# Kernel optimization log

Hardware: AMD Instinct MI355X
Metric: run time of the kernel (lower is better)

Reference implementation:

```python
"""Hybrid diffusion / flow-matching backbone block: DEPTH=4 layers over latent tokens with an un-noised context prefix.

Even layers: one combined input projection split into two parallel head groups,
  (A) bidirectional RWKV-7 time mixing (8 heads x 64, vector-valued delta-rule state), and
  (B) multi-scale centred pooling (4 channel groups, windows 2/4/8/16, mean minus token),
  concatenated into one output projection.
Odd layers: short gated convolution mixer y = W_out(B * conv3(C * (W_in x))).
Every layer is followed by a gated MLP with a depthwise width-3 convolution before the activation.
Sandwich RMSNorm around every sub-layer, adaLN shift/scale/gate from SiLU(c) (latent) or SiLU(c_ctx) (context).
Context tokens share all layer weights, read only context; latent RWKV scans start from the
final context state of the same direction; convolutions / pooling treat context and latent separately.

Inputs: x (BATCH, SEQ, D_MODEL) latent tokens on a raster grid of width GRID_W; c (BATCH, D_MODEL);
ctx (BATCH, CTX_LEN, D_MODEL); c_ctx (D_MODEL,); per-layer weights stacked on a leading layer axis.
Output: latent stream (BATCH, SEQ, D_MODEL).
"""
import jax
import jax.numpy as jnp
from jax import lax

D_MODEL = 1024
BATCH = 8
SEQ = 4096
DEPTH = 4

GRID_W = 64
CTX_LEN = 256
HEAD_DIM = 64
N_RWKV_HEADS = 8
D_RWKV = N_RWKV_HEADS * HEAD_DIM
D_POOL = D_MODEL - D_RWKV
POOL_WINDOWS = (2, 4, 8, 16)
POOL_GROUP = D_POOL // len(POOL_WINDOWS)
D_DECAY_LORA = 32
D_AAA_LORA = 64
D_GATE_LORA = 96
D_RWKV_PROJ = 3 * D_RWKV + 2 * D_DECAY_LORA + 2 * D_AAA_LORA + D_GATE_LORA
D_EVEN_IN = D_RWKV_PROJ + D_POOL
D_FF = 2816
RMS_EPS = 1e-6
GN_EPS = 64e-5


def rmsnorm(x, g):
    xf = x.astype(jnp.float32)
    y = xf * lax.rsqrt(jnp.mean(xf * xf, axis=-1, keepdims=True) + RMS_EPS)
    return (y * g).astype(x.dtype)


def modulate(h, shift, scale):
    return h * (1.0 + scale) + shift


def neighbours(x, grid):
    n_rows, row_len = grid
    bsz, _, ch = x.shape
    xp = jnp.pad(x.reshape(bsz, n_rows, row_len, ch), ((0, 0), (0, 0), (1, 1), (0, 0)))
    return xp[:, :, :-2].reshape(x.shape), xp[:, :, 2:].reshape(x.shape)


def dwconv3(x, w, grid):
    prev, nxt = neighbours(x, grid)
    return prev * w[0] + x * w[1] + nxt * w[2]


def multiscale_pool(x, w_group, scale, grid):
    n_rows, row_len = grid
    bsz, _, ch = x.shape
    xr = x.reshape(bsz, n_rows, row_len, ch).astype(jnp.float32)
    cs = jnp.concatenate([jnp.zeros_like(xr[:, :, :1]), jnp.cumsum(xr, axis=2)], axis=2)
    pos = jnp.arange(row_len)
    outs = []
    for gi, win in enumerate(POOL_WINDOWS):
        sl = slice(gi * POOL_GROUP, (gi + 1) * POOL_GROUP)
        lo = jnp.clip(pos - win // 2, 0, row_len)
        hi = jnp.clip(pos + win // 2, 0, row_len)
        csg = cs[..., sl]
        mean = (jnp.take(csg, hi, axis=2) - jnp.take(csg, lo, axis=2)) / (hi - lo).astype(jnp.float32)[:, None]
        d = (mean - xr[..., sl]).astype(x.dtype)
        outs.append(jnp.einsum('brlc,cd->brld', d, w_group[gi]))
    return jnp.concatenate(outs, axis=-1).reshape(x.shape) * scale


def to_heads(t):
    return t.reshape(t.shape[:-1] + (N_RWKV_HEADS, HEAD_DIM))


def rwkv_inputs(pr, mu, w0, w_up, a0, a_up, g_up, k_k, k_a):
    bsz, seq, _ = pr.shape
    prev, nxt = neighbours(pr, (1, seq))
    pr = pr + mu[0] * (prev - pr) + mu[1] * (nxt - pr)
    o1, o2, o3 = D_RWKV, 2 * D_RWKV, 3 * D_RWKV
    o4 = o3 + 2 * D_DECAY_LORA
    o5 = o4 + 2 * D_AAA_LORA
    r, k, v = pr[..., :o1], pr[..., o1:o2], pr[..., o2:o3]
    lw = pr[..., o3:o4].reshape(bsz, seq, 2, D_DECAY_LORA)
    la = pr[..., o4:o5].reshape(bsz, seq, 2, D_AAA_LORA)
    lg = pr[..., o5:]
    w = w0 + jnp.einsum('bsdr,drc->bsdc', jnp.tanh(lw), w_up)
    w = -jax.nn.softplus(-w.astype(jnp.float32)) - 0.5
    decay = jnp.exp(-jnp.exp(w))
    a = jax.nn.sigmoid(a0 + jnp.einsum('bsdr,drc->bsdc', la, a_up))
    kk = to_heads((k * k_k).astype(jnp.float32))
    kk = kk * lax.rsqrt(jnp.maximum(jnp.sum(kk * kk, axis=-1, keepdims=True), 1e-24))
    kd = k[:, :, None, :] * (1.0 + (a - 1.0) * k_a)
    b = kk[:, :, None] * to_heads(a)
    g = jax.nn.sigmoid(lg) @ g_up
    return (to_heads(r), to_heads(v), kk, to_heads(decay), to_heads(kd), b, g)


def wkv_scan(state, r, v, kk, decay, kd, b, reverse):
    tm = lambda t: jnp.swapaxes(t.astype(jnp.float32), 0, 1)

    def step(S, inp):
        r_t, v_t, kk_t, w_t, k_t, b_t = inp
        sa = jnp.einsum('bhvk,bhk->bhv', S, kk_t)
        S = S * w_t[:, :, None, :] - sa[..., None] * b_t[:, :, None, :] + v_t[..., None] * k_t[:, :, None, :]
        return S, jnp.einsum('bhvk,bhk->bhv', S, r_t)

    state, ys = lax.scan(step, state, (tm(r), tm(v), tm(kk), tm(decay), tm(kd), tm(b)), reverse=reverse)
    return state, jnp.swapaxes(ys, 0, 1)


def rwkv_output(y, r, v, kd, r_k, gn_w, gn_b, g):
    bsz, seq = y.shape[:2]
    mean = jnp.mean(y, axis=-1, keepdims=True)
    yc = y - mean
    yn = yc * lax.rsqrt(jnp.mean(yc * yc, axis=-1, keepdims=True) + GN_EPS)
    yn = yn.reshape(bsz, seq, D_RWKV) * gn_w + gn_b
    coef = jnp.sum(r[:, :, None].astype(jnp.float32) * kd.astype(jnp.float32) * r_k, axis=(2, 4))
    bonus = (coef[..., None] * v).reshape(bsz, seq, D_RWKV)
    return ((yn + bonus) * g).astype(g.dtype)


def even_mixer(h, hc, lat_grid, ctx_grid, want_ctx, w_in, w_out, mu, w0, w_up, a0, a_up, g_up,
               k_k, k_a, r_k, gn_w, gn_b, pool_w, pool_scale):
    p = h @ w_in
    pc = hc @ w_in
    lat = rwkv_inputs(p[..., :D_RWKV_PROJ], mu, w0, w_up, a0, a_up, g_up, k_k, k_a)
    cx = rwkv_inputs(pc[..., :D_RWKV_PROJ], mu, w0, w_up, a0, a_up, g_up, k_k, k_a)
    zero = jnp.zeros((h.shape[0], N_RWKV_HEADS, HEAD_DIM, HEAD_DIM), jnp.float32)
    ys_l, ys_c = [], []
    for d in range(2):
        s_c, y_c = wkv_scan(zero, cx[0], cx[1], cx[2], cx[3][:, :, d], cx[4][:, :, d], cx[5][:, :, d], d == 1)
        _, y_l = wkv_scan(s_c, lat[0], lat[1], lat[2], lat[3][:, :, d], lat[4][:, :, d], lat[5][:, :, d], d == 1)
        ys_l.append(y_l)
        ys_c.append(y_c)

    def merge(inp, ys, pp, grid):
        r, v, _, _, kd, _, g = inp
        y_rwkv = rwkv_output(ys[0] + ys[1], r, v, kd, r_k, gn_w, gn_b, g)
        y_pool = multiscale_pool(pp[..., D_RWKV_PROJ:], pool_w, pool_scale, grid)
        return jnp.concatenate([y_rwkv, y_pool], axis=-1) @ w_out

    y = merge(lat, ys_l, p, lat_grid)
    y_ctx = merge(cx, ys_c, pc, ctx_grid) if want_ctx else None
    return y, y_ctx


def conv_mixer(h, w_in, conv_w, w_out, grid):
    p = h @ w_in
    bg, cg, u = jnp.split(p, 3, axis=-1)
    return (bg * dwconv3(cg * u, conv_w, grid)) @ w_out


def conv_ffn(h, w_up, conv_w, w_down, grid):
    p = h @ w_up
    return (jax.nn.silu(dwconv3(p[..., :D_FF], conv_w, grid)) * p[..., D_FF:]) @ w_down


def setup_inputs(seed: int = 0) -> dict:
    key = jax.random.key(seed)
    ks = iter(jax.random.split(key, 40))
    f32 = jnp.float32
    nrm = lambda shape, s: jax.random.normal(next(ks), shape, f32) * s
    uni = lambda shape, lo, hi: jax.random.uniform(next(ks), shape, f32, lo, hi)
    D = D_MODEL
    ne = (DEPTH + 1) // 2
    no = DEPTH // 2
    return {
        'x': nrm((BATCH, SEQ, D), 1.0),
        'c': nrm((BATCH, D), 1.0),
        'ctx': nrm((BATCH, CTX_LEN, D), 1.0),
        'c_ctx': nrm((D,), 1.0),
        'w_mod': nrm((DEPTH, D, 6 * D), D ** -0.5),
        'b_mod': nrm((DEPTH, 6 * D), 0.02),
        'norm_g': 1.0 + nrm((DEPTH, 4, D), 0.05),
        'ffn_w_up': nrm((DEPTH, D, 2 * D_FF), D ** -0.5),
        'ffn_conv': nrm((DEPTH, 3, D_FF), 3 ** -0.5),
        'ffn_w_down': nrm((DEPTH, D_FF, D), D_FF ** -0.5),
        'ev_w_in': nrm((ne, D, D_EVEN_IN), D ** -0.5),
        'ev_w_out': nrm((ne, D, D), D ** -0.5),
        'ev_mu': uni((ne, 2, D_RWKV_PROJ), 0.0, 0.5),
        'ev_w0': uni((ne, 2, D_RWKV), -4.0, 0.0),
        'ev_w_up': nrm((ne, 2, D_DECAY_LORA, D_RWKV), 0.5 * D_DECAY_LORA ** -0.5),
        'ev_a0': nrm((ne, 2, D_RWKV), 0.5),
        'ev_a_up': nrm((ne, 2, D_AAA_LORA, D_RWKV), D_AAA_LORA ** -0.5),
        'ev_g_up': nrm((ne, D_GATE_LORA, D_RWKV), D_GATE_LORA ** -0.5),
        'ev_k_k': 0.85 + nrm((ne, D_RWKV), 0.05),
        'ev_k_a': 1.0 + nrm((ne, D_RWKV), 0.05),
        'ev_r_k': nrm((ne, N_RWKV_HEADS, HEAD_DIM), 0.1),
        'ev_gn_w': 1.0 + nrm((ne, D_RWKV), 0.05),
        'ev_gn_b': nrm((ne, D_RWKV), 0.02),
        'ev_pool_w': nrm((ne, len(POOL_WINDOWS), POOL_GROUP, POOL_GROUP), POOL_GROUP ** -0.5),
        'ev_pool_scale': 1.0 + nrm((ne, D_POOL), 0.05),
        'od_w_in': nrm((no, D, 3 * D), D ** -0.5),
        'od_conv': nrm((no, 3, D), 3 ** -0.5),
        'od_w_out': nrm((no, D, D), D ** -0.5),
    }


def reference(x, c, ctx, c_ctx, w_mod, b_mod, norm_g, ffn_w_up, ffn_conv, ffn_w_down,
              ev_w_in, ev_w_out, ev_mu, ev_w0, ev_w_up, ev_a0, ev_a_up, ev_g_up, ev_k_k, ev_k_a,
              ev_r_k, ev_gn_w, ev_gn_b, ev_pool_w, ev_pool_scale, od_w_in, od_conv, od_w_out):
    rows = x.shape[1] // GRID_W
    lat_grid = (rows, GRID_W)
    ctx_grid = (1, ctx.shape[1])
    for layer in range(DEPTH):
        i = layer // 2
        even = layer % 2 == 0
        ctx_later = any(j % 2 == 0 for j in range(layer + 1, DEPTH))
        mod = [m[:, None, :] for m in jnp.split(jax.nn.silu(c) @ w_mod[layer] + b_mod[layer], 6, axis=-1)]
        gn = norm_g[layer]
        if even or ctx_later:
            mod_c = jnp.split(jax.nn.silu(c_ctx) @ w_mod[layer] + b_mod[layer], 6, axis=-1)
            hc = modulate(rmsnorm(ctx, gn[0]), mod_c[0], mod_c[1])
        h = modulate(rmsnorm(x, gn[0]), mod[0], mod[1])
        if even:
            y, y_ctx = even_mixer(h, hc, lat_grid, ctx_grid, ctx_later, ev_w_in[i], ev_w_out[i], ev_mu[i],
                                  ev_w0[i], ev_w_up[i], ev_a0[i], ev_a_up[i], ev_g_up[i], ev_k_k[i],
                                  ev_k_a[i], ev_r_k[i], ev_gn_w[i], ev_gn_b[i], ev_pool_w[i], ev_pool_scale[i])
        else:
            y = conv_mixer(h, od_w_in[i], od_conv[i], od_w_out[i], lat_grid)
            y_ctx = conv_mixer(hc, od_w_in[i], od_conv[i], od_w_out[i], ctx_grid) if ctx_later else None
        x = x + mod[2] * rmsnorm(y, gn[1])
        h = modulate(rmsnorm(x, gn[2]), mod[3], mod[4])
        x = x + mod[5] * rmsnorm(conv_ffn(h, ffn_w_up[layer], ffn_conv[layer], ffn_w_down[layer], lat_grid), gn[3])
        if ctx_later:
            ctx = ctx + mod_c[2] * rmsnorm(y_ctx, gn[1])
            hc = modulate(rmsnorm(ctx, gn[2]), mod_c[3], mod_c[4])
            ctx = ctx + mod_c[5] * rmsnorm(conv_ffn(hc, ffn_w_up[layer], ffn_conv[layer], ffn_w_down[layer], ctx_grid), gn[3])
    return x
```

## Files before the change

kernel.hip:

```cpp
#include <hip/hip_runtime.h>
#include <hip/hip_bf16.h>
#include <hip/hip_cooperative_groups.h>
#include <cstdio>
namespace cg = cooperative_groups;

typedef unsigned short u16;
typedef _Float16 h16;
using bf16x8 = __attribute__((ext_vector_type(8))) short;
using f32x4 = __attribute__((ext_vector_type(4))) float;
typedef float f2 __attribute__((ext_vector_type(2)));
using h16x4 = __attribute__((ext_vector_type(4))) _Float16;
using u16x4 = __attribute__((ext_vector_type(4))) unsigned short;
using u16x8 = __attribute__((ext_vector_type(8))) unsigned short;

#ifndef REP_MASK
#define REP_MASK 0
#endif
#ifndef COOP
#define COOP 1
#endif

constexpr int D = 1024, NB = 8, SEQ = 4096, CTX = 256, DEPTH = 4;
constexpr int ML = NB * SEQ;
constexpr int MC = NB * CTX;
constexpr int MT = ML + MC;
constexpr int DFF = 2816;
constexpr int NEV = 2336, NEVP = 2560, DPROJ = 1824;
constexpr int NTHR = 512, NWV = 8;
constexpr int LORA_K = 384, LORA_N = 2560;
constexpr float RMS_EPS = 1e-6f, GN_EPS = 64e-5f;

constexpr size_t SZ_FFNUP = 5632ull * 1024, SZ_FFNDN = 1024ull * 2816, SZ_EVIN = 2560ull * 1024, SZ_SQ = 1024ull * 1024,
                 SZ_LORA = 2560ull * 384, SZ_POOL = 512ull * 512, SZ_ODIN = 3072ull * 1024;
constexpr size_t OFF_FFNUP = 0;
constexpr size_t OFF_FFNDN = OFF_FFNUP + 4 * SZ_FFNUP;
constexpr size_t OFF_EVIN = OFF_FFNDN + 4 * SZ_FFNDN;
constexpr size_t OFF_EVOUT = OFF_EVIN + 2 * SZ_EVIN;
constexpr size_t OFF_LORA = OFF_EVOUT + 2 * SZ_SQ;
constexpr size_t OFF_POOL = OFF_LORA + 2 * SZ_LORA;
constexpr size_t OFF_ODIN = OFF_POOL + 2 * SZ_POOL;
constexpr size_t OFF_ODOUT = OFF_ODIN + 2 * SZ_ODIN;
constexpr size_t W_ELEMS = OFF_ODOUT + 2 * SZ_SQ;
constexpr size_t B_MOD = W_ELEMS * 2;
constexpr size_t B_XC = B_MOD + 4ull * 9 * 6144 * 4;
constexpr size_t B_KINV = B_XC + (size_t)MC * D * 4;
constexpr size_t B_ACT = B_KINV + (size_t)MT * 8 * 4;
constexpr size_t UU = (size_t)MT * 512 * 2;
#define ACT(p, u) ((p).ws + B_ACT + (size_t)(u) * UU)

struct Params {
  const float *x, *c, *ctx, *c_ctx, *w_mod, *b_mod, *norm_g, *ffn_w_up, *ffn_conv, *ffn_w_down,
      *ev_w_in, *ev_w_out, *ev_mu, *ev_w0, *ev_w_up, *ev_a0, *ev_a_up, *ev_g_up, *ev_k_k, *ev_k_a, *ev_r_k,
      *ev_gn_w, *ev_gn_b, *ev_pool_w, *ev_pool_scale, *od_w_in, *od_conv, *od_w_out;
  float* out;
  char* ws;
};

__device__ __forceinline__ u16 f2bf(float f) {
  unsigned u = __float_as_uint(f);
  u += 0x7fffu + ((u >> 16) & 1u);
  return (u16)(u >> 16);
}
__device__ __forceinline__ float bf2f(u16 h) { return __uint_as_float(((unsigned)h) << 16); }
__device__ __forceinline__ float sigmoidf_(float x) { return 1.f / (1.f + __expf(-x)); }
__device__ __forceinline__ float siluf_(float x) { return x / (1.f + __expf(-x)); }

template <int CTRL>
__device__ __forceinline__ float dppf(float x) {
  return __builtin_bit_cast(float, __builtin_amdgcn_update_dpp(0, __builtin_bit_cast(int, x), CTRL, 0xf, 0xf, true));
}
__device__ __forceinline__ float row16_sum(float x) {
  x += dppf<0x128>(x);
  x += dppf<0x124>(x);
  x += dppf<0x122>(x);
  x += dppf<0x121>(x);
  return x;
}
__device__ __forceinline__ float wave_sum(float x) {
  x = row16_sum(x);
  x += __shfl_xor(x, 16);
  x += __shfl_xor(x, 32);
  return x;
}

__device__ __forceinline__ int opaque_tid() { int t = threadIdx.x; asm volatile("" : "+v"(t)); return t; }
__device__ __forceinline__ int opaque_bid() { int t = blockIdx.x; asm volatile("" : "+s"(t)); return t; }
__device__ __forceinline__ int vblock(int bid) { return (bid & 7) * (gridDim.x >> 3) + (bid >> 3); }

__device__ __forceinline__ int map_col(int kind, int nd, int srcN) {
  if (kind == 0) return nd < srcN ? nd : -1;
  if (kind == 1) {
    int t = nd >> 7, r = nd & 127, wc = r >> 6, half = (r >> 5) & 1, j = r & 31;
    return half * DFF + t * 64 + wc * 32 + j;
  }
  int t = nd / 96, r = nd % 96, wc = r / 48, part = (r % 48) >> 4, j = r & 15;
  return part * 1024 + t * 32 + wc * 16 + j;
}

__device__ void conv_tile(const float* __restrict__ src, int srcN, int K, u16* __restrict__ dst, int kind, int tile,
                          int ntn64, float* sT) {
  const int TIDX = opaque_tid(); const int BIDX = opaque_bid(); (void)TIDX; (void)BIDX;
  int tn = tile % ntn64, tk = tile / ntn64;
  int n0 = tn * 64, k0 = tk * 64;
  int tx = TIDX & 63, ty = TIDX >> 6;
  int sc = map_col(kind, n0 + tx, srcN);
#pragma unroll
  for (int kk = ty; kk < 64; kk += 8) {
    float v = sc >= 0 ? src[(size_t)(k0 + kk) * srcN + sc] : 0.f;
    sT[kk * 65 + tx] = v;
  }
  __syncthreads();
  int n = TIDX >> 3, kq = (TIDX & 7) * 8;
  u16x8 o0;
#pragma unroll
  for (int e = 0; e < 8; ++e) o0[e] = f2bf(sT[(kq + e) * 65 + n]);
  u16* d = dst + (size_t)(n0 + n) * K + k0 + kq;
  *(u16x8*)d = o0;
  __syncthreads();
}

__device__ __forceinline__ void pre_phase(const Params& p, char* smem) {
  const int TIDX = opaque_tid(); const int BIDX = opaque_bid(); (void)TIDX; (void)BIDX;
  u16* W = (u16*)p.ws;
  float* sT = (float*)smem;
  constexpr int T_UP = 88 * 16, T_DN = 16 * 44, T_EVIN = 40 * 16, T_SQ = 256, T_ODIN = 48 * 16;
  constexpr int N_BIG = 4 * T_UP + 4 * T_DN + 2 * (T_EVIN + T_SQ + T_ODIN + T_SQ);
  constexpr int N_LORA = 240, N_POOL = 64;
  constexpr int N_SMALL = 2 * (N_LORA + N_POOL);
  constexpr int N_MOD = 4 * 96;
  constexpr int N_ALL = N_BIG + N_SMALL + N_MOD;
  for (int it = BIDX; it < N_ALL; it += gridDim.x) {
    if (it < N_MOD) {
      int l = it / 96, c0 = (it % 96) * 64;
      float* sS = (float*)smem;
      float* sR = sS + 9 * 1024;
      for (int e = TIDX; e < 9 * 1024; e += NTHR) {
        int j = e >> 10, k = e & 1023;
        float cv = j < 8 ? p.c[j * 1024 + k] : p.c_ctx[k];
        sS[e] = siluf_(cv);
      }
      __syncthreads();
      int w = TIDX >> 6, lane = TIDX & 63;
      float acc[9];
#pragma unroll
      for (int j = 0; j < 9; ++j) acc[j] = 0.f;
      const float* wm = p.w_mod + (size_t)l * 1024 * 6144 + c0 + lane;
#pragma unroll 8
      for (int k = w * 128; k < w * 128 + 128; ++k) {
        float wv = wm[(size_t)k * 6144];
#pragma unroll
        for (int j = 0; j < 9; ++j) acc[j] += sS[j * 1024 + k] * wv;
      }
#pragma unroll
      for (int j = 0; j < 9; ++j) sR[(w * 9 + j) * 64 + lane] = acc[j];
      __syncthreads();
      for (int e = TIDX; e < 9 * 64; e += NTHR) {
        int j = e >> 6, cc = e & 63;
        float s = 0.f;
#pragma unroll
        for (int ww = 0; ww < 8; ++ww) s += sR[(ww * 9 + j) * 64 + cc];
        s += p.b_mod[l * 6144 + c0 + cc];
        ((float*)(p.ws + B_MOD))[(size_t)(l * 9 + j) * 6144 + c0 + cc] = s;
      }
      __syncthreads();
      continue;
    }
    int t = it - N_MOD;
    if (t < N_BIG) {
      if (t < 4 * T_UP) {
        int l = t / T_UP;
        conv_tile(p.ffn_w_up + (size_t)l * 1024 * 5632, 5632, 1024, W + OFF_FFNUP + l * SZ_FFNUP, 1, t % T_UP, 88, sT);
        continue;
      }
      t -= 4 * T_UP;
      if (t < 4 * T_DN) {
        int l = t / T_DN;
        conv_tile(p.ffn_w_down + (size_t)l * 2816 * 1024, 1024, 2816, W + OFF_FFNDN + l * SZ_FFNDN, 0, t % T_DN, 16, sT);
        continue;
      }
      t -= 4 * T_DN;
      if (t < 2 * T_EVIN) {
        int i = t / T_EVIN;
        conv_tile(p.ev_w_in + (size_t)i * 1024 * NEV, NEV, 1024, W + OFF_EVIN + i * SZ_EVIN, 0, t % T_EVIN, 40, sT);
        continue;
      }
      t -= 2 * T_EVIN;
      if (t < 2 * T_SQ) {
        int i = t / T_SQ;
        conv_tile(p.ev_w_out + (size_t)i * SZ_SQ, 1024, 1024, W + OFF_EVOUT + i * SZ_SQ, 0, t % T_SQ, 16, sT);
        continue;
      }
      t -= 2 * T_SQ;
      if (t < 2 * T_ODIN) {
        int i = t / T_ODIN;
        conv_tile(p.od_w_in + (size_t)i * 1024 * 3072, 3072, 1024, W + OFF_ODIN + i * SZ_ODIN, 2, t % T_ODIN, 48, sT);
        continue;
      }
      t -= 2 * T_ODIN;
      {
        int i = t / T_SQ;
        conv_tile(p.od_w_out + (size_t)i * SZ_SQ, 1024, 1024, W + OFF_ODOUT + i * SZ_SQ, 0, t % T_SQ, 16, sT);
        continue;
      }
    }
    t -= N_BIG;
    {
      int i = t / (N_LORA + N_POOL);
      int r = t % (N_LORA + N_POOL);
      if (r < N_LORA) {
        u16* dst = W + OFF_LORA + i * SZ_LORA;
        for (int e = r * 4096 + TIDX; e < r * 4096 + 4096; e += NTHR) {
          int n = e / LORA_K, k = e % LORA_K;
          int seg = n >> 9, cc = n & 511;
          float v = 0.f;
          if (seg == 0) { if (k < 32) v = p.ev_w_up[((size_t)(i * 2 + 0) * 32 + k) * 512 + cc]; }
          else if (seg == 1) { if (k >= 32 && k < 64) v = p.ev_w_up[((size_t)(i * 2 + 1) * 32 + (k - 32)) * 512 + cc]; }
          else if (seg == 2) { if (k >= 64 && k < 128) v = p.ev_a_up[((size_t)(i * 2 + 0) * 64 + (k - 64)) * 512 + cc]; }
          else if (seg == 3) { if (k >= 128 && k < 192) v = p.ev_a_up[((size_t)(i * 2 + 1) * 64 + (k - 128)) * 512 + cc]; }
          else { if (k >= 192 && k < 288) v = p.ev_g_up[((size_t)i * 96 + (k - 192)) * 512 + cc]; }
          dst[e] = f2bf(v);
        }
      } else {
        r -= N_LORA;
        u16* dst = W + OFF_POOL + i * SZ_POOL;
        for (int e = r * 4096 + TIDX; e < r * 4096 + 4096; e += NTHR) {
          int n = e >> 9, k = e & 511;
          float v = 0.f;
          int g = n >> 7;
          if ((k >> 7) == g) v = p.ev_pool_w[(((size_t)i * 4 + g) * 128 + (k & 127)) * 128 + (n & 127)] * p.ev_pool_scale[i * 512 + n];
          dst[e] = f2bf(v);
        }
      }
    }
  }
}

__device__ __forceinline__ void row_phase(const Params& p, const bool HAS_Y, const bool HAS_H, int nrows, const u16* __restrict__ Y,
                          const float* __restrict__ modg  , int gate_chunk, const float* __restrict__ gy,
                          const float* __restrict__ gx, const float* __restrict__ modh  , int shift_chunk,
                          u16* __restrict__ H) {
  const int TIDX = opaque_tid(); const int BIDX = opaque_bid();
  const int lane = TIDX & 63;
  const int gw = BIDX * NWV + (TIDX >> 6), nw = gridDim.x * NWV;
  const int rpw = (nrows + nw - 1) / nw;
  const int r_begin = gw * rpw, r_end = min(r_begin + rpw, nrows);
  float* XC = (float*)(p.ws + B_XC);
  float4 gyv[4], gxv[4], gtv[4], shv[4], scv[4];
#pragma unroll
  for (int i = 0; i < 4; ++i) {
    gyv[i] = HAS_Y ? *(const float4*)(gy + i * 256 + lane * 4) : float4{0.f, 0.f, 0.f, 0.f};
    gxv[i] = HAS_H ? *(const float4*)(gx + i * 256 + lane * 4) : float4{0.f, 0.f, 0.f, 0.f};
    gtv[i] = shv[i] = scv[i] = float4{0.f, 0.f, 0.f, 0.f};
  }
  int bcur = -1;
#pragma unroll 1
  for (int row = r_begin; row < r_end; ++row) {
    const int b = row < ML ? (row >> 12) : 8;
    if (b != bcur) {
      bcur = b;
#pragma unroll
      for (int i = 0; i < 4; ++i) {
        const int c = i * 256 + lane * 4;
        if (HAS_Y) gtv[i] = *(const float4*)(modg + (size_t)b * 6144 + gate_chunk * 1024 + c);
        if (HAS_H) {
          shv[i] = *(const float4*)(modh + (size_t)b * 6144 + shift_chunk * 1024 + c);
          scv[i] = *(const float4*)(modh + (size_t)b * 6144 + (shift_chunk + 1) * 1024 + c);
        }
      }
    }
    float* xr = row < ML ? p.out + (size_t)row * D : XC + (size_t)(row - ML) * D;
    float4 xv[4];
    if (HAS_Y) {
#pragma unroll
      for (int i = 0; i < 4; ++i) xv[i] = *(const float4*)(xr + i * 256 + lane * 4);
      float yv[16];
      float ss = 0.f;
#pragma unroll
      for (int i = 0; i < 4; ++i) {
        u16x4 t = *(const u16x4*)(Y + (size_t)row * D + i * 256 + lane * 4);
#pragma unroll
        for (int e = 0; e < 4; ++e) { yv[i * 4 + e] = bf2f(t[e]); ss += yv[i * 4 + e] * yv[i * 4 + e]; }
      }
      ss = wave_sum(ss);
      float rstd = rsqrtf(ss * (1.f / D) + RMS_EPS);
#pragma unroll
      for (int i = 0; i < 4; ++i) {
        xv[i].x += gtv[i].x * (yv[i * 4 + 0] * rstd * gyv[i].x);
        xv[i].y += gtv[i].y * (yv[i * 4 + 1] * rstd * gyv[i].y);
        xv[i].z += gtv[i].z * (yv[i * 4 + 2] * rstd * gyv[i].z);
        xv[i].w += gtv[i].w * (yv[i * 4 + 3] * rstd * gyv[i].w);
      }
    } else {
      const float* src = row < ML ? p.x + (size_t)row * D : p.ctx + (size_t)(row - ML) * D;
#pragma unroll
      for (int i = 0; i < 4; ++i) xv[i] = *(const float4*)(src + i * 256 + lane * 4);
    }
#pragma unroll
    for (int i = 0; i < 4; ++i) *(float4*)(xr + i * 256 + lane * 4) = xv[i];
    if (HAS_H) {
      float ss = 0.f;
#pragma unroll
      for (int i = 0; i < 4; ++i) ss += xv[i].x * xv[i].x + xv[i].y * xv[i].y + xv[i].z * xv[i].z + xv[i].w * xv[i].w;
      ss = wave_sum(ss);
      float rstd = rsqrtf(ss * (1.f / D) + RMS_EPS);
#pragma unroll
      for (int i = 0; i < 4; ++i) {
        u16x4 o;
        o[0] = f2bf(xv[i].x * rstd * gxv[i].x * (1.f + scv[i].x) + shv[i].x);
        o[1] = f2bf(xv[i].y * rstd * gxv[i].y * (1.f + scv[i].y) + shv[i].y);
        o[2] = f2bf(xv[i].z * rstd * gxv[i].z * (1.f + scv[i].z) + shv[i].z);
        o[3] = f2bf(xv[i].w * rstd * gxv[i].w * (1.f + scv[i].w) + shv[i].w);
        *(u16x4*)(H + (size_t)row * D + i * 256 + lane * 4) = o;
      }
    }
  }
}

enum { EPI_BF16 = 0, EPI_FFN = 1, EPI_ODD = 2, EPI_LORA = 3 };

struct GemmP {
  const u16* A1; const u16* A2; int lda1, lda2, ksplit;
  const u16* Bt; int K; int ntn; int mtiles; int conv;
  u16* C; int ldc;
  const float* cw;
  int cwC;
  const float* w0; const float* a0; h16* lout;
};

__device__ __forceinline__ bool seg_start(int a) { return a < ML ? ((a & 63) == 0) : (((a - ML) & 255) == 0); }
__device__ __forceinline__ bool seg_end(int a) { return a < ML ? ((a & 63) == 63) : (((a - ML) & 255) == 255); }

#define RAW_BARRIER() do { asm volatile("s_waitcnt lgkmcnt(0)" ::: "memory"); __builtin_amdgcn_s_barrier(); } while (0)
constexpr int GSTAGE = 65536;
constexpr int NSTG = 2;
constexpr int SMEM_BYTES = NSTG * GSTAGE;

template <int NT, int EPI>
__device__ __forceinline__ void gemm_phase(const GemmP& g, char* smem) {
  const int TIDX = opaque_tid(); const int BIDX = opaque_bid(); (void)TIDX; (void)BIDX;
  constexpr int BN = 64 * NT;
  const int tid = TIDX, wid = tid >> 6, lane = tid & 63, wr = wid >> 2, wc = wid & 3, fr = lane & 15, fq = lane >> 4;
  const int ntiles = g.mtiles * g.ntn;
  const int sr = tid >> 3;
  const int scol = ((tid & 7) ^ ((sr >> 1) & 7)) * 8;
  const int sw0 = ((fq) ^ (fr >> 1)) * 8, sw1 = ((4 + fq) ^ (fr >> 1)) * 8;
#pragma unroll 1
  for (int tile = vblock(BIDX); tile < ntiles; tile += gridDim.x) {
    int grp_ = tile / (8 * g.ntn), rem_ = tile - grp_ * 8 * g.ntn;
    int nt = rem_ >> 3, mt = grp_ * 8 + (rem_ & 7);
    const int row0 = mt * 256;
    const int n0 = nt * BN;
    f32x4 acc[8][NT];
#pragma unroll
    for (int m = 0; m < 8; ++m)
#pragma unroll
      for (int n = 0; n < NT; ++n) acc[m][n] = f32x4{0.f, 0.f, 0.f, 0.f};
    const int nk = g.K >> 6;
    const u16* bbase = g.Bt + (size_t)(n0 + sr) * g.K + scol;
    auto piece = [&](int t, int st, int q) {
      char* base = smem + st * GSTAGE + tid * 16;
      int kk = t << 6;
      if (q < 4) {
        const u16* Ab; int lda;
        if (kk < g.ksplit) { Ab = g.A1 + kk; lda = g.lda1; } else { Ab = g.A2 + (kk - g.ksplit); lda = g.lda2; }
        const u16* ap = Ab + (size_t)(row0 + sr + 64 * q) * lda + scol;
        __builtin_amdgcn_global_load_lds((const unsigned*)(ap), (unsigned*)(base + q * 8192), 16, 0, 0);
      } else {
        const int qq = (NT == 3 && q == 7) ? 2 : q - 4;
        __builtin_amdgcn_global_load_lds((const unsigned*)(bbase + (size_t)(64 * qq) * g.K + kk), (unsigned*)(base + 32768 + (q - 4) * 8192), 16, 0, 0);
      }
    };
    auto issue = [&](int t, int st) {
#pragma unroll
      for (int q = 0; q < 8; ++q) piece(t, st, q);
    };
    issue(0, 0);
#pragma unroll 1
    for (int t = 0; t < nk; ++t) {
      const int st = t & 1;
      asm volatile("s_waitcnt vmcnt(0)" ::: "memory");
      RAW_BARRIER();
      const bool more = t + 1 < nk;
      const u16* SA = (const u16*)(smem + st * GSTAGE);
      const u16* SB = (const u16*)(smem + st * GSTAGE + 32768);
#pragma unroll
      for (int ks = 0; ks < 2; ++ks) {
        const int sw = ks ? sw1 : sw0;
        bf16x8 Bf[NT];
#pragma unroll
        for (int n = 0; n < NT; ++n) Bf[n] = *(const bf16x8*)(SB + (wc * 16 * NT + n * 16 + fr) * 64 + sw);
#pragma unroll
        for (int mh = 0; mh < 2; ++mh) {
          bf16x8 At[4];
#pragma unroll
          for (int m = 0; m < 4; ++m) At[m] = *(const bf16x8*)(SA + (wr * 128 + mh * 64 + m * 16 + fr) * 64 + sw);
#pragma unroll
          for (int m = 0; m < 4; ++m) {
#pragma unroll
            for (int n = 0; n < NT; ++n)
              acc[mh * 4 + m][n] = __builtin_amdgcn_mfma_f32_16x16x32_bf16(At[m], Bf[n], acc[mh * 4 + m][n], 0, 0, 0);
            if (ks == 0) {
              if (more) piece(t + 1, st ^ 1, mh * 4 + m);
            }
          }
        }
      }
    }
    __syncthreads();
    if (EPI == EPI_BF16) {
#pragma unroll
      for (int m = 0; m < 8; ++m)
#pragma unroll
        for (int j = 0; j < 4; ++j) {
          int r = wr * 128 + m * 16 + fq * 4 + j;
          size_t ro = (size_t)(row0 + r) * g.ldc + n0 + wc * 16 * NT + fr;
#pragma unroll
          for (int n = 0; n < NT; ++n) g.C[ro + n * 16] = f2bf(acc[m][n][j]);
        }
    } else if (EPI == EPI_LORA) {
      const int seg = n0 >> 9;
      h16* dst = g.lout + (size_t)seg * MT * 512 + (size_t)row0 * 512 + (n0 & 511) + wc * 16 * NT + fr;
      float bias[NT];
#pragma unroll
      for (int n = 0; n < NT; ++n) {
        int cc = (n0 & 511) + wc * 16 * NT + n * 16 + fr;
        bias[n] = seg < 2 ? g.w0[seg * 512 + cc] : (seg < 4 ? g.a0[(seg - 2) * 512 + cc] : 0.f);
      }
      auto lora_store = [&](auto fn) {
        unsigned ro = (unsigned)(wr * 128 + fq * 4) * 512;
#pragma unroll
        for (int m = 0; m < 8; ++m) {
          asm volatile("" : "+v"(ro));
#pragma unroll
          for (int n = 0; n < NT; ++n)
#pragma unroll
            for (int j = 0; j < 4; ++j)
              dst[ro + j * 512 + n * 16] = (h16)fn(acc[m][n][j] + bias[n]);
          ro += 16 * 512;
          __syncthreads();
        }
      };
      if (seg < 2) {
        lora_store([](float v) { float sp = -v > 20.f ? -v : __logf(1.f + __expf(-v)); return -__expf(-sp - 0.5f); });
      } else if (seg < 4) {
        lora_store([](float v) { return sigmoidf_(v); });
      } else {
        lora_store([](float v) { return v; });
      }
    } else {
      constexpr int CW = (EPI == EPI_FFN) ? 128 : 64;
      constexpr int CPW = CW / 4;
      constexpr int NA = CPW / 16;
      float* sC = (float*)smem;
      constexpr int LDC = (EPI == EPI_FFN) ? DFF : D;
      const int colofs = wc * CPW + fr;
      {
        float* sb = sC + (wr * 128 + fq * 4) * CW + colofs;
#pragma unroll
        for (int m = 0; m < 8; ++m)
#pragma unroll
          for (int n = 0; n < NA; ++n)
#pragma unroll
            for (int j = 0; j < 4; j += 3) {
              float u = (EPI == EPI_FFN) ? acc[m][n][j] : acc[m][1][j] * acc[m][2][j];
              sb[(m * 16 + j) * CW + n * 16] = u;
            }
      }
      __syncthreads();
      float cwv[NA][3];
#pragma unroll
      for (int n = 0; n < NA; ++n) {
        int ch = nt * CW + colofs + n * 16;
        cwv[n][0] = g.cw[ch]; cwv[n][1] = g.cw[g.cwC + ch]; cwv[n][2] = g.cw[2 * g.cwC + ch];
      }
      const bool lat = row0 < ML;
      const int segmask = lat ? 63 : 255;
      u16* const cbase = g.C + (size_t)row0 * LDC + nt * CW + colofs;
      int rb = wr * 128 + fq * 4;
#pragma unroll
      for (int m = 0; m < 8; ++m) {
        asm volatile("" : "+v"(rb));
        const int so = rb * CW + colofs;
        const unsigned co = (unsigned)rb * LDC;
#pragma unroll
        for (int n = 0; n < NA; ++n) {
          float c4[4];
#pragma unroll
// ... 107 lines not shown
#pragma unroll
      for (int dd = 0; dd < 16; ++dd) {
        int d = dd - 8, jj = pos + d;
        bool ok = d >= -half && d < half && jj >= 0 && jj < Lr;
        float mk = ok ? 1.f : 0.f;
#pragma unroll
        for (int e = 0; e < 8; ++e) sum[e] += mk * bf2f(pw[dd][e]);
      }
      int lo = max(pos - half, 0), hi = min(pos + half, Lr);
      float inv = 1.f / (float)(hi - lo);
      u16x8 o;
#pragma unroll
      for (int e = 0; e < 8; ++e) o[e] = f2bf(sum[e] * inv - bf2f(pw[8][e]));
      *(u16x8*)(Dp + (size_t)row * 512 + lane * 8) = o;
    }
  }
}

__device__ __forceinline__ void scan_phase(const Params& p, int i, const h16* __restrict__ R, const h16* __restrict__ Kk,
                                           const h16* __restrict__ V, const h16* __restrict__ W0, const h16* __restrict__ W1,
                                           const h16* __restrict__ A0, const h16* __restrict__ A1, u16* __restrict__ Y0,
                                           u16* __restrict__ Y1, char* smem) {
  const int TIDX = opaque_tid(); const int BIDX = opaque_bid();
  const int tid = TIDX, wid = tid >> 6, lane = tid & 63;
  const int grp = lane >> 4, j16 = lane & 15;
  const float* KINV = (const float*)(p.ws + B_KINV);
  float* sOp = (float*)smem;
  const bool stager = tid >= 256;
  const int stid = tid & 255;
#pragma unroll 1
  for (int item = BIDX; item < 256; item += gridDim.x) {
    int half = item & 1, dir = (item >> 1) & 1, h = (item >> 2) & 7, b = item >> 5;
    const h16* Wd = dir ? W1 : W0;
    const h16* Ad = dir ? A1 : A0;
    u16* Yd = dir ? Y1 : Y0;
    int ss = stid >> 4, c4 = (stid & 15) * 4;
    float kkp[4], kap[4];
#pragma unroll
    for (int e = 0; e < 4; ++e) { kkp[e] = p.ev_k_k[i * 512 + h * 64 + c4 + e]; kap[e] = p.ev_k_a[i * 512 + h * 64 + c4 + e]; }
    const int rowA = half * 32 + (wid & 3) * 8 + grp * 2;
    f2 S0a = {0.f, 0.f}, S0b = {0.f, 0.f}, S1a = {0.f, 0.f}, S1b = {0.f, 0.f};

    auto tok_row = [&](int cidx, int s) -> int {
      if (cidx < 16) { int q = cidx * 16 + s; int tk = dir ? 255 - q : q; return ML + b * 256 + tk; }
      int q = (cidx - 16) * 16 + s; int tk = dir ? 4095 - q : q; return b * 4096 + tk;
    };
    h16x4 lr, lk, lv, lw, la; float linv;
    auto gload = [&](int cidx) {
      size_t o = (size_t)tok_row(cidx, ss) * 512 + h * 64 + c4;
      lr = *(const h16x4*)(R + o); lk = *(const h16x4*)(Kk + o); lv = *(const h16x4*)(V + o);
      lw = *(const h16x4*)(Wd + o); la = *(const h16x4*)(Ad + o);
      linv = KINV[(size_t)tok_row(cidx, ss) * 8 + h];
    };
    auto lstore = [&](int buf) {
      float* base = sOp + (size_t)buf * 16 * 6 * 64 + ss * 6 * 64 + c4;
      float4 kk4, w4, b4, kd4, r4, v4;
      float* kkf = (float*)&kk4; float* wf = (float*)&w4; float* bfp = (float*)&b4; float* kdf = (float*)&kd4;
      float* rf = (float*)&r4; float* vf = (float*)&v4;
#pragma unroll
      for (int e = 0; e < 4; ++e) {
        float k = (float)lk[e], a = (float)la[e];
        float kk = k * kkp[e] * linv;
        kkf[e] = kk;
        wf[e] = __expf((float)lw[e]);
        bfp[e] = kk * a;
        kdf[e] = k * (1.f + (a - 1.f) * kap[e]);
        rf[e] = (float)lr[e];
        vf[e] = (float)lv[e];
      }
      *(float4*)(base + 0 * 64) = kk4; *(float4*)(base + 1 * 64) = w4; *(float4*)(base + 2 * 64) = b4;
      *(float4*)(base + 3 * 64) = kd4; *(float4*)(base + 4 * 64) = r4; *(float4*)(base + 5 * 64) = v4;
    };
    __syncthreads();
    if (stager) { gload(0); lstore(0); }
    __syncthreads();
    constexpr int NCH = 16 + 256;
#pragma unroll 1
    for (int cidx = 0; cidx < NCH; ++cidx) {
      int buf = cidx & 1;
      if (stager) {
        if (cidx + 1 < NCH) { gload(cidx + 1); lstore(buf ^ 1); }
      } else {
        const float* cb = sOp + (size_t)buf * 16 * 6 * 64;
        float yk0 = 0.f, yk1 = 0.f;
        const float* lb = cb + j16 * 4;
        const float* vb = cb + 5 * 64 + rowA;
        float4 c_kk = *(const float4*)(lb + 0 * 64), c_w = *(const float4*)(lb + 1 * 64), c_b = *(const float4*)(lb + 2 * 64),
               c_kd = *(const float4*)(lb + 3 * 64), c_r = *(const float4*)(lb + 4 * 64);
        float2 c_v = *(const float2*)(vb);
#pragma unroll
        for (int s = 0; s < 16; ++s) {
          float4 n_kk, n_w, n_b, n_kd, n_r; float2 n_v;
          if (s < 15) {
            const float* nb = lb + (s + 1) * 6 * 64;
            n_kk = *(const float4*)(nb + 0 * 64); n_w = *(const float4*)(nb + 1 * 64); n_b = *(const float4*)(nb + 2 * 64);
            n_kd = *(const float4*)(nb + 3 * 64); n_r = *(const float4*)(nb + 4 * 64);
            n_v = *(const float2*)(vb + (s + 1) * 6 * 64);
          }
          const f2 kka = {c_kk.x, c_kk.y}, kkb = {c_kk.z, c_kk.w}, wa = {c_w.x, c_w.y}, wb = {c_w.z, c_w.w};
          const f2 ba = {c_b.x, c_b.y}, bb = {c_b.z, c_b.w}, kda = {c_kd.x, c_kd.y}, kdb = {c_kd.z, c_kd.w};
          const f2 ra = {c_r.x, c_r.y}, rb = {c_r.z, c_r.w};
          f2 t0 = __builtin_elementwise_fma(S0b, kkb, S0a * kka);
          f2 t1 = __builtin_elementwise_fma(S1b, kkb, S1a * kka);
          float sa0 = t0.x + t0.y, sa1 = t1.x + t1.y;
          const f2 v0 = {c_v.x, c_v.x}, v1 = {c_v.y, c_v.y};
          f2 u0a = v0 * kda, u0b = v0 * kdb, u1a = v1 * kda, u1b = v1 * kdb;
          sa0 = row16_sum(sa0);
          sa1 = row16_sum(sa1);
          const f2 ns0 = {-sa0, -sa0}, ns1 = {-sa1, -sa1};
          u0a = __builtin_elementwise_fma(ns0, ba, u0a); u0b = __builtin_elementwise_fma(ns0, bb, u0b);
          u1a = __builtin_elementwise_fma(ns1, ba, u1a); u1b = __builtin_elementwise_fma(ns1, bb, u1b);
          S0a = __builtin_elementwise_fma(S0a, wa, u0a); S0b = __builtin_elementwise_fma(S0b, wb, u0b);
          S1a = __builtin_elementwise_fma(S1a, wa, u1a); S1b = __builtin_elementwise_fma(S1b, wb, u1b);
          f2 q0 = __builtin_elementwise_fma(S0b, rb, S0a * ra);
          f2 q1 = __builtin_elementwise_fma(S1b, rb, S1a * ra);
          float y0 = q0.x + q0.y, y1 = q1.x + q1.y;
          y0 = row16_sum(y0);
          y1 = row16_sum(y1);
          if (j16 == s) { yk0 = y0; yk1 = y1; }
          if (s < 15) { c_kk = n_kk; c_w = n_w; c_b = n_b; c_kd = n_kd; c_r = n_r; c_v = n_v; }
        }
        size_t o = (size_t)tok_row(cidx, j16) * 512 + h * 64 + rowA;
        unsigned pk = (unsigned)f2bf(yk0) | ((unsigned)f2bf(yk1) << 16);
        *(unsigned*)(Yd + o) = pk;
      }
      __syncthreads();
    }
  }
}

__device__ __forceinline__ float grp8_sum(float x) {
  x += __shfl_xor(x, 1);
  x += __shfl_xor(x, 2);
  x += __shfl_xor(x, 4);
  return x;
}
__device__ __forceinline__ void merge_phase(const Params& p, int i, int nrows, const h16* __restrict__ R, const h16* __restrict__ Kk,
                                            const h16* __restrict__ V, const h16* __restrict__ A0, const h16* __restrict__ A1,
                                            const h16* __restrict__ Gt, u16* Y0, const u16* __restrict__ Y1) {
  const int TIDX = opaque_tid(); const int BIDX = opaque_bid();
  const int lane = TIDX & 63;
  const int gw = BIDX * NWV + (TIDX >> 6), nw = gridDim.x * NWV;
  float gnw[8], gnb[8], ka[8], rk[8];
#pragma unroll
  for (int e = 0; e < 8; ++e) {
    int c = i * 512 + lane * 8 + e;
    gnw[e] = p.ev_gn_w[c]; gnb[e] = p.ev_gn_b[c]; ka[e] = p.ev_k_a[c]; rk[e] = p.ev_r_k[c];
  }
#pragma unroll 1
  for (int row = gw; row < nrows; row += nw) {
    size_t o = (size_t)row * 512 + lane * 8;
    u16x8 y0 = *(const u16x8*)(Y0 + o), y1 = *(const u16x8*)(Y1 + o);
    f16x8 k8 = *(const f16x8*)(Kk + o), a08 = *(const f16x8*)(A0 + o), a18 = *(const f16x8*)(A1 + o);
    f16x8 r8 = *(const f16x8*)(R + o), v8 = *(const f16x8*)(V + o), g8 = *(const f16x8*)(Gt + o);
    float y[8], s = 0.f, cf = 0.f;
#pragma unroll
    for (int e = 0; e < 8; ++e) {
      y[e] = bf2f(y0[e]) + bf2f(y1[e]);
      s += y[e];
      float kd = (float)k8[e] * (2.f + ((float)a08[e] + (float)a18[e] - 2.f) * ka[e]);
      cf += (float)r8[e] * rk[e] * kd;
    }
    float mean = grp8_sum(s) * (1.f / 64.f);
    cf = grp8_sum(cf);
    float vs = 0.f;
#pragma unroll
    for (int e = 0; e < 8; ++e) { y[e] -= mean; vs += y[e] * y[e]; }
    float rs = rsqrtf(grp8_sum(vs) * (1.f / 64.f) + GN_EPS);
    u16x8 ov;
#pragma unroll
    for (int e = 0; e < 8; ++e) ov[e] = f2bf((y[e] * rs * gnw[e] + gnb[e] + cf * (float)v8[e]) * (float)g8[e]);
    *(u16x8*)(Y0 + o) = ov;
  }
}

constexpr int NPHASES = 34;
enum { T_PRE = 0, T_ROW, T_GEMM_BF16, T_PREP1, T_LORA, T_SCAN, T_MERGE, T_FFN, T_ODD };

__global__ void __launch_bounds__(NTHR, 1) mega(Params p, int ph_lo, int ph_hi, int coop) {
  __shared__ __attribute__((aligned(16))) char smem[SMEM_BYTES];
  cg::grid_group grid = cg::this_grid();
  const u16* W = (const u16*)p.ws;
  const float* MOD = (const float*)(p.ws + B_MOD);
  u16* H = (u16*)ACT(p, 0);
  u16* Y = (u16*)ACT(p, 2);
  u16* G = (u16*)ACT(p, 4);
  u16* P = (u16*)ACT(p, 6);
  h16* Rr = (h16*)ACT(p, 2);
  h16* Kk = (h16*)ACT(p, 3);
  h16* Vv = (h16*)ACT(p, 4);
  u16* Dp = (u16*)ACT(p, 5);
  u16* L = (u16*)ACT(p, 0);
  h16* LO = (h16*)ACT(p, 6);
  u16* YP = (u16*)ACT(p, 1);
  u16* Y0 = (u16*)ACT(p, 0);
  u16* Y1 = (u16*)ACT(p, 5);
  u16* G1 = (u16*)ACT(p, 4);

#pragma unroll 1
  for (int ph = ph_lo; ph < ph_hi; ++ph) {
    int type, l = 0, pos = 0;
    if (ph == 0) type = T_PRE;
    else if (ph == 1) { type = T_ROW; pos = -1; }
    else {
// ... 100 lines not shown
```

Baseline: 7.686 ms.

## Pre-tile weight layout, software-pipeline LDS fragment loads, and batch RWKV output reductions

Weights are now written in a pre-tiled, pre-swizzled block layout, so each GEMM B-tile load reads one contiguous chunk instead of strided rows. The GEMM inner loop double-buffers A/B fragment reads from LDS so the next fragment loads overlap the current MFMAs. In the RWKV scan, the per-step 16-lane reductions of the readout are deferred and replaced by a single butterfly transpose-sum over 16 values, which cuts the DPP reduction count. The cost is extra registers for the buffered fragments and the 16-entry arrays, which may lower occupancy.

```diff
diff --git a/kernel.hip b/kernel.hip
--- a/kernel.hip
+++ b/kernel.hip
@@ -76,6 +76,18 @@
   x += dppf<0x121>(x);
   return x;
 }
+__device__ __forceinline__ float row16_transpose_sum(const float (&q)[16], int j16) {
+  const bool b3 = (j16 & 8) != 0, b2 = (j16 & 4) != 0, b1 = (j16 & 2) != 0, b0 = (j16 & 1) != 0;
+  float r1[8], r2[4], r3[2];
+#pragma unroll
+  for (int i = 0; i < 8; ++i) { float keep = b3 ? q[i + 8] : q[i], send = b3 ? q[i] : q[i + 8]; r1[i] = keep + dppf<0x140>(send); }
+#pragma unroll
+  for (int i = 0; i < 4; ++i) { float keep = b2 ? r1[i + 4] : r1[i], send = b2 ? r1[i] : r1[i + 4]; r2[i] = keep + dppf<0x141>(send); }
+#pragma unroll
+  for (int i = 0; i < 2; ++i) { float keep = b1 ? r2[i + 2] : r2[i], send = b1 ? r2[i] : r2[i + 2]; r3[i] = keep + dppf<0x1B>(send); }
+  float keep = b0 ? r3[1] : r3[0], send = b0 ? r3[0] : r3[1];
+  return keep + dppf<0xB1>(send);
+}
 __device__ __forceinline__ float wave_sum(float x) {
   x = row16_sum(x);
   x += __shfl_xor(x, 16);
@@ -95,6 +107,12 @@
   }
   int t = nd / 96, r = nd % 96, wc = r / 48, part = (r % 48) >> 4, j = r & 15;
   return part * 1024 + t * 32 + wc * 16 + j;
+}
+
+__device__ __forceinline__ size_t wt_off(int n, int k, int K, int BN) {
+  int nb = n / BN, nr = n - nb * BN;
+  int pos = ((k >> 3) & 7) ^ ((nr >> 1) & 7);
+  return ((size_t)nb * (K >> 6) + (k >> 6)) * (size_t)(BN * 64) + nr * 64 + pos * 8 + (k & 7);
 }
 
 __device__ void conv_tile(const float* __restrict__ src, int srcN, int K, u16* __restrict__ dst, int kind, int tile,
@@ -114,7 +132,7 @@
   u16x8 o0;
 #pragma unroll
   for (int e = 0; e < 8; ++e) o0[e] = f2bf(sT[(kq + e) * 65 + n]);
-  u16* d = dst + (size_t)(n0 + n) * K + k0 + kq;
+  u16* d = dst + wt_off(n0 + n, k0 + kq, K, kind == 2 ? 192 : 256);
   *(u16x8*)d = o0;
   __syncthreads();
 }
@@ -210,6 +228,7 @@
       if (r < N_LORA) {
         u16* dst = W + OFF_LORA + i * SZ_LORA;
         for (int e = r * 4096 + TIDX; e < r * 4096 + 4096; e += NTHR) {
+          const int e_K = LORA_K;
           int n = e / LORA_K, k = e % LORA_K;
           int seg = n >> 9, cc = n & 511;
           float v = 0.f;
@@ -218,17 +237,18 @@
           else if (seg == 2) { if (k >= 64 && k < 128) v = p.ev_a_up[((size_t)(i * 2 + 0) * 64 + (k - 64)) * 512 + cc]; }
           else if (seg == 3) { if (k >= 128 && k < 192) v = p.ev_a_up[((size_t)(i * 2 + 1) * 64 + (k - 128)) * 512 + cc]; }
           else { if (k >= 192 && k < 288) v = p.ev_g_up[((size_t)i * 96 + (k - 192)) * 512 + cc]; }
-          dst[e] = f2bf(v);
+          dst[wt_off(n, k, e_K, 256)] = f2bf(v);
         }
       } else {
         r -= N_LORA;
         u16* dst = W + OFF_POOL + i * SZ_POOL;
         for (int e = r * 4096 + TIDX; e < r * 4096 + 4096; e += NTHR) {
+          const int e_K = 512;
           int n = e >> 9, k = e & 511;
           float v = 0.f;
           int g = n >> 7;
           if ((k >> 7) == g) v = p.ev_pool_w[(((size_t)i * 4 + g) * 128 + (k & 127)) * 128 + (n & 127)] * p.ev_pool_scale[i * 512 + n];
-          dst[e] = f2bf(v);
+          dst[wt_off(n, k, e_K, 256)] = f2bf(v);
         }
       }
     }
@@ -356,7 +376,7 @@
 #pragma unroll
       for (int n = 0; n < NT; ++n) acc[m][n] = f32x4{0.f, 0.f, 0.f, 0.f};
     const int nk = g.K >> 6;
-    const u16* bbase = g.Bt + (size_t)(n0 + sr) * g.K + scol;
+    const u16* bbase = g.Bt + (size_t)nt * (g.K >> 6) * (BN * 64) + tid * 8;
     auto piece = [&](int t, int st, int q) {
       char* base = smem + st * GSTAGE + tid * 16;
       int kk = t << 6;
@@ -367,7 +387,7 @@
         __builtin_amdgcn_global_load_lds((const unsigned*)(ap), (unsigned*)(base + q * 8192), 16, 0, 0);
       } else {
         const int qq = (NT == 3 && q == 7) ? 2 : q - 4;
-        __builtin_amdgcn_global_load_lds((const unsigned*)(bbase + (size_t)(64 * qq) * g.K + kk), (unsigned*)(base + 32768 + (q - 4) * 8192), 16, 0, 0);
+        __builtin_amdgcn_global_load_lds((const unsigned*)(bbase + (size_t)t * (BN * 64) + qq * 4096), (unsigned*)(base + 32768 + (q - 4) * 8192), 16, 0, 0);
       }
     };
     auto issue = [&](int t, int st) {
@@ -383,26 +403,41 @@
       const bool more = t + 1 < nk;
       const u16* SA = (const u16*)(smem + st * GSTAGE);
       const u16* SB = (const u16*)(smem + st * GSTAGE + 32768);
-#pragma unroll
-      for (int ks = 0; ks < 2; ++ks) {
-        const int sw = ks ? sw1 : sw0;
-        bf16x8 Bf[NT];
-#pragma unroll
-        for (int n = 0; n < NT; ++n) Bf[n] = *(const bf16x8*)(SB + (wc * 16 * NT + n * 16 + fr) * 64 + sw);
-#pragma unroll
-        for (int mh = 0; mh < 2; ++mh) {
-          bf16x8 At[4];
-#pragma unroll
-          for (int m = 0; m < 4; ++m) At[m] = *(const bf16x8*)(SA + (wr * 128 + mh * 64 + m * 16 + fr) * 64 + sw);
-#pragma unroll
-          for (int m = 0; m < 4; ++m) {
-#pragma unroll
-            for (int n = 0; n < NT; ++n)
-              acc[mh * 4 + m][n] = __builtin_amdgcn_mfma_f32_16x16x32_bf16(At[m], Bf[n], acc[mh * 4 + m][n], 0, 0, 0);
-            if (ks == 0) {
-              if (more) piece(t + 1, st ^ 1, mh * 4 + m);
-            }
+      const u16* pa = SA + (wr * 128 + fr) * 64;
+      const u16* pb = SB + (wc * 16 * NT + fr) * 64;
+      bf16x8 Ac[4], An[4], Bc[NT], Bn[NT];
+#pragma unroll
+      for (int n = 0; n < NT; ++n) Bc[n] = *(const bf16x8*)(pb + n * 16 * 64 + sw0);
+#pragma unroll
+      for (int m = 0; m < 4; ++m) Ac[m] = *(const bf16x8*)(pa + m * 16 * 64 + sw0);
+#pragma unroll
+      for (int u = 0; u < 4; ++u) {
+        const int mh = u & 1;
+        if (u < 3) {
+          const int nmh = (u + 1) & 1, nsw = ((u + 1) >> 1) ? sw1 : sw0;
+#pragma unroll
+          for (int m = 0; m < 4; ++m) An[m] = *(const bf16x8*)(pa + (nmh * 64 + m * 16) * 64 + nsw);
+        }
+        if (u == 1) {
+#pragma unroll
+          for (int n = 0; n < NT; ++n) Bn[n] = *(const bf16x8*)(pb + n * 16 * 64 + sw1);
+        }
+#pragma unroll
+        for (int m = 0; m < 4; ++m) {
+#pragma unroll
+          for (int n = 0; n < NT; ++n)
+            acc[mh * 4 + m][n] = __builtin_amdgcn_mfma_f32_16x16x32_bf16(Ac[m], Bc[n], acc[mh * 4 + m][n], 0, 0, 0);
+          if (u < 2) {
+            if (more) piece(t + 1, st ^ 1, u * 4 + m);
           }
+        }
+        if (u < 3) {
+#pragma unroll
+          for (int m = 0; m < 4; ++m) Ac[m] = An[m];
+        }
+        if (u == 1) {
+#pragma unroll
+          for (int n = 0; n < NT; ++n) Bc[n] = Bn[n];
         }
       }
     }
@@ -676,7 +711,7 @@
         if (cidx + 1 < NCH) { gload(cidx + 1); lstore(buf ^ 1); }
       } else {
         const float* cb = sOp + (size_t)buf * 16 * 6 * 64;
-        float yk0 = 0.f, yk1 = 0.f;
+        float qa0[16], qa1[16];
         const float* lb = cb + j16 * 4;
         const float* vb = cb + 5 * 64 + rowA;
         float4 c_kk = *(const float4*)(lb + 0 * 64), c_w = *(const float4*)(lb + 1 * 64), c_b = *(const float4*)(lb + 2 * 64),
@@ -708,12 +743,10 @@
           S1a = __builtin_elementwise_fma(S1a, wa, u1a); S1b = __builtin_elementwise_fma(S1b, wb, u1b);
           f2 q0 = __builtin_elementwise_fma(S0b, rb, S0a * ra);
           f2 q1 = __builtin_elementwise_fma(S1b, rb, S1a * ra);
-          float y0 = q0.x + q0.y, y1 = q1.x + q1.y;
-          y0 = row16_sum(y0);
-          y1 = row16_sum(y1);
-          if (j16 == s) { yk0 = y0; yk1 = y1; }
+          qa0[s] = q0.x + q0.y; qa1[s] = q1.x + q1.y;
           if (s < 15) { c_kk = n_kk; c_w = n_w; c_b = n_b; c_kd = n_kd; c_r = n_r; c_v = n_v; }
         }
+        const float yk0 = row16_transpose_sum(qa0, j16), yk1 = row16_transpose_sum(qa1, j16);
         size_t o = (size_t)tok_row(cidx, j16) * 512 + h * 64 + rowA;
         unsigned pk = (unsigned)f2bf(yk0) | ((unsigned)f2bf(yk1) << 16);
         *(unsigned*)(Yd + o) = pk;
```

Result: faster. 7.475 ms (-2.7%).
